# Kernel optimization log

Measured on AMD Instinct MI355X. Metric: run time of the kernel, lower is better.

## Reference

```python
import jax, jax.numpy as jnp
from jax import lax

D_MODEL = 1024
BATCH = 2
SEQ = 8192
DEPTH = 2

GRID_W = 64
CTX_LEN = 256
HEAD_DIM = 64
GQA_HEADS = 8
GQA_KV_HEADS = 2
GQA_GROUP = GQA_HEADS // GQA_KV_HEADS
NA_HEADS = 8
NA_KH = 8
NA_KW = 16
MLA_HEADS = 8
MLA_NOPE = 64
MLA_ROPE = 32
MLA_V = 64
MLA_KV_RANK = 256
N_BRANCH = 3
D_FF = 4 * D_MODEL
Q_BLOCK = 128
ROPE_THETA = 10000.0
EPS = 1e-6
IN_SIZES = (
    GQA_HEADS * HEAD_DIM,
    GQA_KV_HEADS * HEAD_DIM,
    GQA_KV_HEADS * HEAD_DIM,
    NA_HEADS * HEAD_DIM,
    NA_HEADS * HEAD_DIM,
    NA_HEADS * HEAD_DIM,
    MLA_HEADS * (MLA_NOPE + MLA_ROPE),
    MLA_KV_RANK,
    MLA_ROPE,
    N_BRANCH * D_MODEL,
)
W_IN_COLS = sum(IN_SIZES)


def rmsnorm(x, g):
    xf = x.astype(jnp.float32)
    y = xf * lax.rsqrt(jnp.mean(xf * xf, axis=-1, keepdims=True) + EPS)
    return (y * g.astype(jnp.float32)).astype(x.dtype)


def modulate(h, shift, scale):
    return h * (1 + scale) + shift


def split_cols(p):
    pts = []
    acc = 0
    for sz in IN_SIZES[:-1]:
        acc += sz
        pts.append(acc)
    return jnp.split(p, pts, axis=-1)


def axial_angles(n_tokens, rot_dim):
    t = jnp.arange(n_tokens, dtype=jnp.int32)
    row = (t // GRID_W).astype(jnp.float32)
    col = (t % GRID_W).astype(jnp.float32)
    half = rot_dim // 2
    inv_freq = ROPE_THETA ** (-jnp.arange(0, half, 2, dtype=jnp.float32) / half)
    return row[:, None] * inv_freq, col[:, None] * inv_freq


def rope_1d(x, ang):
    cos = jnp.cos(ang)[:, None, :].astype(x.dtype)
    sin = jnp.sin(ang)[:, None, :].astype(x.dtype)
    x1, x2 = jnp.split(x, 2, axis=-1)
    return jnp.concatenate([x1 * cos - x2 * sin, x2 * cos + x1 * sin], axis=-1)


def rope_axial(x, angles):
    ang_row, ang_col = angles
    xr, xc = jnp.split(x, 2, axis=-1)
    return jnp.concatenate([rope_1d(xr, ang_row), rope_1d(xc, ang_col)], axis=-1)


def sdpa_blocks(q, k, v, scale):
    b, s = q.shape[:2]
    nb = s // Q_BLOCK
    qb = jnp.swapaxes(q.reshape((b, nb, Q_BLOCK) + q.shape[2:]), 0, 1)

    def one(qblk):
        sc = jnp.einsum('bqkgd,btkd->bkgqt', qblk, k).astype(jnp.float32) * scale
        p = jax.nn.softmax(sc, axis=-1).astype(v.dtype)
        return jnp.einsum('bkgqt,btke->bqkge', p, v)

    o = lax.map(one, qb)
    return jnp.swapaxes(o, 0, 1).reshape(b, s, q.shape[2] * q.shape[3] * v.shape[-1])


def neighbourhood_attention(q, k, v, k_ctx, v_ctx, rpb):
    b, s, h, d = q.shape
    rows = s // GRID_W
    kh = min(NA_KH, rows)
    kw = NA_KW
    scale = d ** -0.5
    qg = q.reshape(b, rows, GRID_W, h, d)
    kg = k.reshape(b, rows, GRID_W, h, d)
    vg = v.reshape(b, rows, GRID_W, h, d)
    cols = jnp.arange(GRID_W, dtype=jnp.int32)
    col_start = jnp.clip(cols - kw // 2, 0, GRID_W - kw)
    col_idx = col_start[:, None] + jnp.arange(kw, dtype=jnp.int32)[None, :]
    col_bias_idx = col_idx - cols[:, None] + (NA_KW - 1)
    n_win = kh * kw

    def one(args):
        r, q_row = args
        rs = jnp.clip(r - kh // 2, 0, rows - kh)
        k_rows = lax.dynamic_slice_in_dim(kg, rs, kh, axis=1)
        v_rows = lax.dynamic_slice_in_dim(vg, rs, kh, axis=1)
        k_win = k_rows[:, :, col_idx]
        v_win = v_rows[:, :, col_idx]
        row_bias_idx = rs + jnp.arange(kh, dtype=jnp.int32) - r + (NA_KH - 1)
        bias = rpb[:, row_bias_idx][:, :, col_bias_idx]
        bias = jnp.transpose(bias, (0, 2, 1, 3))[None].astype(jnp.float32)
        s_win = jnp.einsum('bqhd,biqjhd->bhqij', q_row, k_win).astype(jnp.float32) * scale + bias
        s_ctx = jnp.einsum('bqhd,bthd->bhqt', q_row, k_ctx).astype(jnp.float32) * scale
        sc = jnp.concatenate([s_win.reshape(b, h, GRID_W, n_win), s_ctx], axis=-1)
        p = jax.nn.softmax(sc, axis=-1).astype(v.dtype)
        p_win = p[..., :n_win].reshape(b, h, GRID_W, kh, kw)
        p_ctx = p[..., n_win:]
        return (jnp.einsum('bhqij,biqjhd->bqhd', p_win, v_win)
                + jnp.einsum('bhqt,bthd->bqhd', p_ctx, v_ctx))

    o = lax.map(one, (jnp.arange(rows, dtype=jnp.int32), jnp.swapaxes(qg, 0, 1)))
    return jnp.swapaxes(o, 0, 1).reshape(b, s, h * d)


def project(h, w_in, q_norm, k_norm, kv_norm, w_uk, w_uv, ang_a, ang_m):
    b, n, _ = h.shape
    (ga_q, ga_k, ga_v, na_q, na_k, na_v, ml_q, ml_ckv, ml_kr, gates) = split_cols(h @ w_in)
    ga_q = rmsnorm(ga_q.reshape(b, n, GQA_HEADS, HEAD_DIM), q_norm)
    ga_k = rmsnorm(ga_k.reshape(b, n, GQA_KV_HEADS, HEAD_DIM), k_norm)
    ga_v = ga_v.reshape(b, n, GQA_KV_HEADS, HEAD_DIM)
    na_q = na_q.reshape(b, n, NA_HEADS, HEAD_DIM)
    na_k = na_k.reshape(b, n, NA_HEADS, HEAD_DIM)
    na_v = na_v.reshape(b, n, NA_HEADS, HEAD_DIM)
    ml_q = ml_q.reshape(b, n, MLA_HEADS, MLA_NOPE + MLA_ROPE)
    q_nope, q_rope = ml_q[..., :MLA_NOPE], ml_q[..., MLA_NOPE:]
    c_kv = rmsnorm(ml_ckv, kv_norm)
    k_nope = (c_kv @ w_uk).reshape(b, n, MLA_HEADS, MLA_NOPE)
    ml_v = (c_kv @ w_uv).reshape(b, n, MLA_HEADS, MLA_V)
    k_rope = ml_kr[:, :, None, :]
    if ang_a is not None:
        ga_q = rope_axial(ga_q, ang_a)
        ga_k = rope_axial(ga_k, ang_a)
        q_rope = rope_axial(q_rope, ang_m)
        k_rope = rope_axial(k_rope, ang_m)
    ml_q = jnp.concatenate([q_nope, q_rope], axis=-1)
    ml_k = jnp.concatenate([k_nope, jnp.broadcast_to(k_rope, (b, n, MLA_HEADS, MLA_ROPE))], axis=-1)
    gates = jax.nn.sigmoid(gates.astype(jnp.float32)).astype(h.dtype).reshape(b, n, N_BRANCH, D_MODEL)
    return {'ga_q': ga_q, 'ga_k': ga_k, 'ga_v': ga_v, 'na_q': na_q, 'na_k': na_k, 'na_v': na_v,
            'ml_q': ml_q, 'ml_k': ml_k, 'ml_v': ml_v, 'gates': gates}


def merge(ya, yb, yc, gates, w_o_gqa, w_o_na, w_o_mla, w_out):
    y = (gates[..., 0, :] * (ya @ w_o_gqa)
         + gates[..., 1, :] * (yb @ w_o_na)
         + gates[..., 2, :] * (yc @ w_o_mla))
    return y @ w_out


def parallel_mixer(h_lat, h_ctx, w_in, q_norm, k_norm, rpb, kv_norm, w_uk, w_uv,
                   w_o_gqa, w_o_na, w_o_mla, w_out, ang_a, ang_m, with_ctx):
    b, s, _ = h_lat.shape
    pl = project(h_lat, w_in, q_norm, k_norm, kv_norm, w_uk, w_uv, ang_a, ang_m)
    pc = project(h_ctx, w_in, q_norm, k_norm, kv_norm, w_uk, w_uv, None, None)
    sc_a = HEAD_DIM ** -0.5
    sc_m = (MLA_NOPE + MLA_ROPE) ** -0.5
    k_all = jnp.concatenate([pl['ga_k'], pc['ga_k']], axis=1)
    v_all = jnp.concatenate([pl['ga_v'], pc['ga_v']], axis=1)
    ya = sdpa_blocks(pl['ga_q'].reshape(b, s, GQA_KV_HEADS, GQA_GROUP, HEAD_DIM), k_all, v_all, sc_a)
    yb = neighbourhood_attention(pl['na_q'], pl['na_k'], pl['na_v'], pc['na_k'], pc['na_v'], rpb)
    mk_all = jnp.concatenate([pl['ml_k'], pc['ml_k']], axis=1)
    mv_all = jnp.concatenate([pl['ml_v'], pc['ml_v']], axis=1)
    yc = sdpa_blocks(pl['ml_q'][:, :, :, None, :], mk_all, mv_all, sc_m)
    out_lat = merge(ya, yb, yc, pl['gates'], w_o_gqa, w_o_na, w_o_mla, w_out)
    if not with_ctx:
        return out_lat, None
    bc, cl, _ = h_ctx.shape
    ca = sdpa_blocks(pc['ga_q'].reshape(bc, cl, GQA_KV_HEADS, GQA_GROUP, HEAD_DIM), pc['ga_k'], pc['ga_v'], sc_a)
    cb = sdpa_blocks(pc['na_q'][:, :, :, None, :], pc['na_k'], pc['na_v'], sc_a)
    cc = sdpa_blocks(pc['ml_q'][:, :, :, None, :], pc['ml_k'], pc['ml_v'], sc_m)
    out_ctx = merge(ca, cb, cc, pc['gates'], w_o_gqa, w_o_na, w_o_mla, w_out)
    return out_lat, out_ctx


def sq_relu_mlp(h, w1, w2):
    return jnp.square(jax.nn.relu(h @ w1)) @ w2


def setup_inputs(seed: int = 0) -> dict:
    key = jax.random.key(seed)
    ks = jax.random.split(key, 24)
    d = D_MODEL

    def nrm(k, shape, scale):
        return jax.random.normal(k, shape, jnp.float32) * scale

    def gain(k, shape):
        return 1.0 + 0.01 * jax.random.normal(k, shape, jnp.float32)

    return {
        'x': nrm(ks[0], (BATCH, SEQ, d), 1.0),
        'c': nrm(ks[1], (BATCH, d), 1.0),
        'ctx': nrm(ks[2], (BATCH, CTX_LEN, d), 1.0),
        'c_ctx': nrm(ks[3], (d,), 1.0),
        'w_mod': nrm(ks[4], (DEPTH, d, 6 * d), 0.5 * d ** -0.5),
        'b_mod': nrm(ks[5], (DEPTH, 6 * d), 0.02),
        'norm1_g': gain(ks[6], (DEPTH, d)),
        'norm2_g': gain(ks[7], (DEPTH, d)),
        'w_in': nrm(ks[8], (DEPTH, d, W_IN_COLS), d ** -0.5),
        'gqa_q_norm': gain(ks[9], (DEPTH, HEAD_DIM)),
        'gqa_k_norm': gain(ks[10], (DEPTH, HEAD_DIM)),
        'na_rpb': nrm(ks[11], (DEPTH, NA_HEADS, 2 * NA_KH - 1, 2 * NA_KW - 1), 0.1),
        'mla_kv_norm': gain(ks[12], (DEPTH, MLA_KV_RANK)),
        'mla_w_uk': nrm(ks[13], (DEPTH, MLA_KV_RANK, MLA_HEADS * MLA_NOPE), MLA_KV_RANK ** -0.5),
        'mla_w_uv': nrm(ks[14], (DEPTH, MLA_KV_RANK, MLA_HEADS * MLA_V), MLA_KV_RANK ** -0.5),
        'w_o_gqa': nrm(ks[15], (DEPTH, GQA_HEADS * HEAD_DIM, d), (GQA_HEADS * HEAD_DIM) ** -0.5),
        'w_o_na': nrm(ks[16], (DEPTH, NA_HEADS * HEAD_DIM, d), (NA_HEADS * HEAD_DIM) ** -0.5),
        'w_o_mla': nrm(ks[17], (DEPTH, MLA_HEADS * MLA_V, d), (MLA_HEADS * MLA_V) ** -0.5),
        'w_out': nrm(ks[18], (DEPTH, d, d), d ** -0.5),
        'w_mlp1': nrm(ks[19], (DEPTH, d, D_FF), d ** -0.5),
        'w_mlp2': nrm(ks[20], (DEPTH, D_FF, d), D_FF ** -0.5),
        'final_norm_g': gain(ks[21], (d,)),
    }


def reference(x, c, ctx, c_ctx, w_mod, b_mod, norm1_g, norm2_g, w_in, gqa_q_norm, gqa_k_norm,
              na_rpb, mla_kv_norm, mla_w_uk, mla_w_uv, w_o_gqa, w_o_na, w_o_mla, w_out,
              w_mlp1, w_mlp2, final_norm_g):
    s = x.shape[1]
    ang_a = axial_angles(s, HEAD_DIM)
    ang_m = axial_angles(s, MLA_ROPE)
    cond_lat = jax.nn.silu(c)
    cond_ctx = jax.nn.silu(c_ctx)[None, :]
    for l in range(DEPTH):
        with_ctx = l < DEPTH - 1
        m_lat = (cond_lat @ w_mod[l] + b_mod[l])[:, None, :]
        m_ctx = (cond_ctx @ w_mod[l] + b_mod[l])[:, None, :]
        sh1, sc1, g1, sh2, sc2, g2 = jnp.split(m_lat, 6, axis=-1)
        csh1, csc1, cg1, csh2, csc2, cg2 = jnp.split(m_ctx, 6, axis=-1)
        h_lat = modulate(rmsnorm(x, norm1_g[l]), sh1, sc1)
        h_ctx = modulate(rmsnorm(ctx, norm1_g[l]), csh1, csc1)
        a_lat, a_ctx = parallel_mixer(h_lat, h_ctx, w_in[l], gqa_q_norm[l], gqa_k_norm[l], na_rpb[l],
                                      mla_kv_norm[l], mla_w_uk[l], mla_w_uv[l], w_o_gqa[l], w_o_na[l],
# ... rest of the reference not shown
```

## Files before the change

kernel.hip:

```cpp
#include <hip/hip_runtime.h>
#include <hip/hip_cooperative_groups.h>
#include <cstdio>
#include <cstdint>
namespace cg = cooperative_groups;

#ifndef DUPMASK
#define DUPMASK 0
#endif
#ifndef N_LAUNCH_MODE
#define N_LAUNCH_MODE 1
#endif

#define LAS __attribute__((address_space(3)))
#define GAS __attribute__((address_space(1)))
typedef unsigned short bf16_t;
typedef short bf16x8 __attribute__((ext_vector_type(8)));
typedef short s16x4 __attribute__((ext_vector_type(4)));
typedef float f32x2 __attribute__((ext_vector_type(2)));
typedef float f32x4 __attribute__((ext_vector_type(4)));
typedef float f32x16 __attribute__((ext_vector_type(16)));
typedef unsigned u32x2 __attribute__((ext_vector_type(2)));
typedef unsigned u32x4 __attribute__((ext_vector_type(4)));
typedef __bf16 bf16x2_t __attribute__((ext_vector_type(2)));

constexpr int DM = 1024, SEQ = 8192, NLAT = 16384, CTXL = 256, NCTX = 512, MP = 16896, DFF = 4096;
constexpr int WIN_COLS = 6432;
constexpr int PQ_LD = 2304, PKV_LD = 1792, GATE_LD = 3072;
constexpr float EPS = 1e-6f;
constexpr float LOG2E = 1.4426950408889634f;
constexpr int NPH = 24;

constexpr size_t KiB = 1024, MiB = 1u << 20;
constexpr size_t WS_MOD = 0;
constexpr size_t WS_BAR = 512 * KiB;
constexpr size_t WS_TABA = 1 * MiB;
constexpr size_t WS_TABM = 3 * MiB;
constexpr size_t WS_XC = 4 * MiB;
constexpr size_t WS_W1T = 6 * MiB, WS_W2T = 14 * MiB, WS_WINT = 22 * MiB, WS_WUKVT = 35 * MiB, WS_WO3T = 35 * MiB + 512 * KiB, WS_WOUTT = 38 * MiB + 512 * KiB;
constexpr size_t WS_H = 40 * MiB + 512 * KiB;
constexpr size_t WS_PQ = WS_H + (size_t)MP * 1024 * 2;
constexpr size_t WS_PKV = WS_PQ + (size_t)MP * PQ_LD * 2;
constexpr size_t WS_CKV = WS_PKV + (size_t)MP * PKV_LD * 2;
constexpr size_t WS_MLAKN = WS_CKV + (size_t)MP * 256 * 2;
constexpr size_t WS_MLAV = WS_MLAKN + (size_t)MP * 512 * 2;
constexpr size_t WS_KR = WS_MLAV + (size_t)MP * 512 * 2;
constexpr size_t WS_END = WS_KR + (size_t)MP * 32 * 2;
constexpr size_t WS_GATES = WS_PKV;
constexpr size_t WS_HID = WS_PQ;
static_assert(WS_GATES + (size_t)MP * GATE_LD * 2 <= WS_KR, "gates overlay");
static_assert(WS_HID + (size_t)MP * DFF * 2 <= WS_END, "hid overlay");
static_assert(WS_END <= 256 * MiB, "workspace");

constexpr int LDS_BYTES = 147456;

__device__ __forceinline__ float bf2f(bf16_t v) { return __uint_as_float(((unsigned)v) << 16); }
__device__ __forceinline__ float bflo(unsigned w) { return __uint_as_float(w << 16); }
__device__ __forceinline__ float bfhi(unsigned w) { return __uint_as_float(w & 0xffff0000u); }
__device__ __forceinline__ unsigned pk2(float lo, float hi) { f32x2 v = {lo, hi}; bf16x2_t b = __builtin_convertvector(v, bf16x2_t); return __builtin_bit_cast(unsigned, b); }
__device__ __forceinline__ bf16_t f2bf(float f) { return (bf16_t)(pk2(f, 0.f) & 0xffffu); }
__device__ __forceinline__ float wave_sum(float v) {
    v += __int_as_float(__builtin_amdgcn_update_dpp(0, __float_as_int(v), 0xB1, 0xf, 0xf, true));
    v += __int_as_float(__builtin_amdgcn_update_dpp(0, __float_as_int(v), 0x4E, 0xf, 0xf, true));
    v += __int_as_float(__builtin_amdgcn_update_dpp(0, __float_as_int(v), 0x141, 0xf, 0xf, true));
    v += __int_as_float(__builtin_amdgcn_update_dpp(0, __float_as_int(v), 0x140, 0xf, 0xf, true));
    const float s0 = __int_as_float(__builtin_amdgcn_readlane(__float_as_int(v), 0)), s1 = __int_as_float(__builtin_amdgcn_readlane(__float_as_int(v), 16));
    const float s2 = __int_as_float(__builtin_amdgcn_readlane(__float_as_int(v), 32)), s3 = __int_as_float(__builtin_amdgcn_readlane(__float_as_int(v), 48));
    return (s0 + s1) + (s2 + s3);
}
__device__ __forceinline__ float swap_max(float m) { auto rr = __builtin_amdgcn_permlane32_swap(__float_as_uint(m), __float_as_uint(m), false, false); return fmaxf(__uint_as_float(rr[0]), __uint_as_float(rr[1])); }
__device__ __forceinline__ float swap_sum(float m) { auto rr = __builtin_amdgcn_permlane32_swap(__float_as_uint(m), __float_as_uint(m), false, false); return __uint_as_float(rr[0]) + __uint_as_float(rr[1]); }
__device__ __forceinline__ float fast_sigmoid(float x) { return fmaxf(__builtin_amdgcn_rcpf(1.f + __builtin_amdgcn_exp2f(-x * LOG2E)), 1e-30f); }

namespace pg8 {
constexpr int BM = 256, BK = 64, HALF = 128, HTB = HALF * BK * 2, STAGE_BYTES = 8 * HTB, NXCD = 8, WGM = 8;
__device__ __forceinline__ int lds_byte(int r, int c) { const int st = (r >> 4) * 2 + (c >> 5), rr = r & 15, cc = c & 31, ob = rr * 64 + cc * 2; return st * 1024 + (ob ^ (((ob >> 9) & 1) << 5)); }
__device__ __forceinline__ void stage_rc(int b, int& R, int& C) { const int st = b / 1024, sb = b % 1024, swz = sb ^ (((sb >> 9) & 1) << 5); R = (st >> 1) * 16 + swz / 64; C = (st & 1) * 32 + (swz % 64) / 2; }
__device__ __forceinline__ int perm32(int rho) { const int n = rho >> 4, i = rho & 15; return 8 * (i >> 2) + 4 * n + (i & 3); }

struct Unit { const char* a; const char* b; int nt; int kind; int pm; int pn; };

template <class Epi, class Sched>
__device__ __forceinline__ void gemm_phase(const int tid, LAS unsigned char* lds, const int lda, const int ldb, const Sched& S, const Epi& E) {
    const int wid = __builtin_amdgcn_readfirstlane(tid >> 6), lane = tid & 63, wr = wid >> 2, wc = wid & 3, fr = lane & 15, fq = lane >> 4;
    unsigned voffA[2], voffB[2];
#pragma unroll
    for (int i = 0; i < 2; ++i) { int R, C; stage_rc(tid * 16 + i * 8192, R, C); const int Rb = (R & ~31) + perm32(R & 31);
        voffA[i] = (unsigned)(R * lda + C) * 2u; voffB[i] = (unsigned)(Rb * ldb + C) * 2u; }
    const size_t kstep = (size_t)(BK * 2);
    const size_t hstepA = (size_t)HALF * lda * 2, hstepB = (size_t)HALF * ldb * 2;
    const unsigned ldsw = (unsigned)wid * 1024u;
    const int aoff = lds_byte(wr * 64 + fr, fq * 8), boff = lds_byte(wc * 32 + fr, fq * 8);
#define PG8_SA(b, h) (((b) * 2 + (h)) * HTB)
#define PG8_SB(b, h) ((4 + (b) * 2 + (h)) * HTB)
#define PG8_STAGE(bufoff, gbase, voff) do { _Pragma("unroll") for (int _i = 0; _i < 2; ++_i) \
        __builtin_amdgcn_global_load_lds((const unsigned*)((const char*)(gbase) + (voff)[_i]), (LAS unsigned*)(lds + (bufoff) + ldsw + _i * 8192), 16, 0, 0); } while (0)
#define PG8_LDA(dst, b, h) do { _Pragma("unroll") for (int m = 0; m < 4; ++m) _Pragma("unroll") for (int k = 0; k < 2; ++k) dst[m][k] = *(const LAS bf16x8*)(lds + PG8_SA(b, h) + aoff + m * 2048 + k * 1024); } while (0)
#define PG8_LDB(dst, b, h) do { _Pragma("unroll") for (int n = 0; n < 2; ++n) _Pragma("unroll") for (int k = 0; k < 2; ++k) dst[n][k] = *(const LAS bf16x8*)(lds + PG8_SB(b, h) + boff + n * 2048 + k * 1024); } while (0)
#define PG8_MMA(ai, bj, At, Bt) do { __builtin_amdgcn_s_setprio(1); _Pragma("unroll") for (int m = 0; m < 4; ++m) _Pragma("unroll") for (int n = 0; n < 2; ++n) _Pragma("unroll") for (int k = 0; k < 2; ++k) \
        acc[ai][bj][m][n] = __builtin_amdgcn_mfma_f32_16x16x32_bf16(Bt[n][k], At[m][k], acc[ai][bj][m][n], 0, 0, 0); __builtin_amdgcn_s_setprio(0); } while (0)
#define PG8_WAIT_V(n) asm volatile("s_waitcnt vmcnt(" #n ")" ::: "memory")
#define PG8_WAIT_L(n) asm volatile("s_waitcnt lgkmcnt(" #n ")" ::: "memory")
#define PG8_BAR __builtin_amdgcn_s_barrier()
#define PG8_SCHED __builtin_amdgcn_sched_barrier(0)
    Unit cur, nxt; int ui = 0;
    if (!S.next(0, cur)) return;
    f32x4 acc[2][2][4][2];
#pragma unroll
    for (int a = 0; a < 2; ++a)
#pragma unroll
        for (int b = 0; b < 2; ++b)
#pragma unroll
            for (int m = 0; m < 4; ++m)
#pragma unroll
                for (int n = 0; n < 2; ++n) acc[a][b][m][n] = (f32x4){0.f, 0.f, 0.f, 0.f};
    bf16x8 At[4][2], B0[2][2], B1[2][2];
    const char* cA = cur.a; const char* cB = cur.b;
    PG8_STAGE(PG8_SB(0, 0), cB, voffB); PG8_STAGE(PG8_SB(0, 1), cB + hstepB, voffB); PG8_STAGE(PG8_SA(0, 0), cA, voffA); PG8_STAGE(PG8_SA(0, 1), cA + hstepA, voffA);
    if (wr == 1) PG8_BAR;
    PG8_WAIT_V(2); PG8_BAR;
    PG8_STAGE(PG8_SB(1, 0), cB + kstep, voffB); PG8_STAGE(PG8_SA(1, 0), cA + kstep, voffA); PG8_STAGE(PG8_SB(1, 1), cB + hstepB + kstep, voffB);
    PG8_WAIT_V(6); PG8_BAR;
    for (;;) {
        const bool has_next = S.next(ui + 1, nxt);
        const char* nA = has_next ? nxt.a : cA; const char* nB = has_next ? nxt.b : cB;
        const int nt = cur.nt;
        for (int t = 0; t < nt; t += 2) {
            if constexpr (Epi::HOOK) { if (t == 8 || t == 16) { if (wr == 0) PG8_BAR; E.hook(acc, cur, (t >> 3) - 1, wr, wc, fr, fq); if (wr == 1) PG8_BAR; } }
            const bool last = (t == nt - 2);
            const char* a1 = cA + (size_t)(t + 1) * kstep;
            const char* a2 = last ? nA : cA + (size_t)(t + 2) * kstep; const char* b2 = last ? nB : cB + (size_t)(t + 2) * kstep;
            const char* a3 = a2 + kstep; const char* b3 = b2 + kstep;
            PG8_LDB(B0, 0, 0); PG8_LDB(B1, 0, 1); PG8_SCHED; PG8_LDA(At, 0, 0); PG8_STAGE(PG8_SA(1, 1), a1 + hstepA, voffA);
            PG8_WAIT_V(8); PG8_WAIT_L(0); PG8_BAR; PG8_MMA(0, 0, At, B0); PG8_MMA(0, 1, At, B1); PG8_BAR; PG8_SCHED;
            PG8_LDA(At, 0, 1); PG8_STAGE(PG8_SB(0, 0), b2, voffB); PG8_STAGE(PG8_SB(0, 1), b2 + hstepB, voffB); PG8_STAGE(PG8_SA(0, 0), a2, voffA);
// ... 3 lines not shown
            PG8_LDA(At, 1, 1); PG8_STAGE(PG8_SB(1, 0), b3, voffB); PG8_STAGE(PG8_SB(1, 1), b3 + hstepB, voffB); PG8_STAGE(PG8_SA(1, 0), a3, voffA);
            PG8_WAIT_V(8); PG8_WAIT_L(0); PG8_BAR; PG8_MMA(1, 0, At, B0); PG8_MMA(1, 1, At, B1); PG8_BAR; PG8_SCHED;
        }
        if (wr == 0) PG8_BAR;
        E(acc, cur, wr, wc, fr, fq);
        if (!has_next) break;
#pragma unroll
        for (int a = 0; a < 2; ++a)
#pragma unroll
            for (int b = 0; b < 2; ++b)
#pragma unroll
                for (int m = 0; m < 4; ++m)
#pragma unroll
                    for (int n = 0; n < 2; ++n) acc[a][b][m][n] = (f32x4){0.f, 0.f, 0.f, 0.f};
        cur = nxt; cA = nA; cB = nB; ++ui;
        if (wr == 1) PG8_BAR;
    }
    PG8_WAIT_V(0);
    PG8_BAR;
#undef PG8_SA
#undef PG8_SB
#undef PG8_STAGE
#undef PG8_LDA
#undef PG8_LDB
#undef PG8_MMA
#undef PG8_WAIT_V
#undef PG8_WAIT_L
#undef PG8_BAR
#undef PG8_SCHED
}

struct TileSched {
    int nM, nN, nwg, G, c; const char* A; const char* Bt; size_t atile, btile; int nt;
    int nchunk = 0, nlat_mine = 0;
    __device__ __forceinline__ void init(int nM_, int nN_, int G_, int c_, const void* A_, int lda, const void* Bt_, int ldb, int K) {
        nM = nM_; nN = nN_; nwg = nM * nN; G = G_; c = c_; A = (const char*)A_; Bt = (const char*)Bt_; atile = (size_t)BM * lda * 2; btile = (size_t)BM * ldb * 2; nt = K / BK; }
    __device__ __forceinline__ void split_ctx(int nchunk_) { nchunk = nchunk_; nlat_mine = c < nwg ? (nwg - c + G - 1) / G : 0; }
    __device__ __forceinline__ bool next(int i, Unit& u) const {
        if (nchunk > 0 && i >= nlat_mine) {
            const long s = (long)(i - nlat_mine) * G + c; if (s >= 2 * nN * nchunk) return false;
            const int chunk = (int)s % nchunk, up = (int)s / nchunk, ntc = nt / nchunk;
            u.pm = 64 + up / nN; u.pn = up % nN; u.nt = ntc; u.kind = 1 + chunk;
            u.a = A + (size_t)u.pm * atile + (size_t)chunk * ntc * (BK * 2); u.b = Bt + (size_t)u.pn * btile + (size_t)chunk * ntc * (BK * 2); return true;
        }
        const long L = (long)i * G + c; if (L >= nwg) return false;
        int wgid = (int)L; { const int q = nwg / NXCD, r = nwg % NXCD, xcd = wgid % NXCD, off = wgid / NXCD; wgid = (xcd < r ? xcd * (q + 1) : r * (q + 1) + (xcd - r) * q) + off; }
        const int nig = WGM * nN, gid = wgid / nig, fm = gid * WGM, gsz = (nM - fm) < WGM ? (nM - fm) : WGM;
        u.pm = fm + ((wgid % nig) % gsz); u.pn = (wgid % nig) / gsz;
        u.a = A + (size_t)u.pm * atile; u.b = Bt + (size_t)u.pn * btile; u.nt = nt; u.kind = 0; return true;
    }
};
__device__ __forceinline__ size_t gate_tile(int br, int pm, int pn) { return ((size_t)((br * 66 + pm) * 4 + pn)) * 65536; }
enum { EK_QKV = 0, EK_UKV, EK_GATE, EK_MERGE, EK_RES, EK_SQRELU };
template <int EK> struct Epi {
    bf16_t* o0; bf16_t* o1;
    const bf16_t* gates;
    const float* xin_lat; const float* xin_ctx; float* xout_lat; float* xout_ctx; const float* gmod; float* part;
    static constexpr bool HOOK = (EK == EK_MERGE);
    __device__ __forceinline__ void hook(f32x4 (&acc)[2][2][4][2], const Unit& u, const int seg, int wr, int wc, int fr, int fq) const {
        const int tid8 = (((wr * 4 + wc) * 64) + fq * 16 + fr) * 8;
        const GAS bf16_t* gp = (const GAS bf16_t*)gates + gate_tile(seg, u.pm, u.pn) + tid8;
        constexpr size_t NEXT = (size_t)66 * 4 * 65536;
#pragma unroll
        for (int ai = 0; ai < 2; ++ai) {
            asm volatile("" : "+v"(gp));
#pragma unroll
            for (int m = 0; m < 4; ++m) {
#pragma unroll
                for (int bj = 0; bj < 2; ++bj) {
                    const u32x4 ga = *(const GAS u32x4*)(gp + bj * 4096), gb = *(const GAS u32x4*)(gp + bj * 4096 + NEXT);
                    f32x4 r0, r1;
                    r0[0] = bflo(ga.x) * __builtin_amdgcn_rcpf(bflo(gb.x)); r0[1] = bfhi(ga.x) * __builtin_amdgcn_rcpf(bfhi(gb.x));
                    r0[2] = bflo(ga.y) * __builtin_amdgcn_rcpf(bflo(gb.y)); r0[3] = bfhi(ga.y) * __builtin_amdgcn_rcpf(bfhi(gb.y));
                    r1[0] = bflo(ga.z) * __builtin_amdgcn_rcpf(bflo(gb.z)); r1[1] = bfhi(ga.z) * __builtin_amdgcn_rcpf(bfhi(gb.z));
                    r1[2] = bflo(ga.w) * __builtin_amdgcn_rcpf(bflo(gb.w)); r1[3] = bfhi(ga.w) * __builtin_amdgcn_rcpf(bfhi(gb.w));
                    acc[ai][bj][m][0] *= r0; acc[ai][bj][m][1] *= r1;
                }
                gp += 2 * 4096;
            }
        }
    }
    __device__ __forceinline__ void operator()(f32x4 (&acc)[2][2][4][2], const Unit& u, int wr, int wc, int fr, int fq) const {
        const int row0 = u.pm * BM + wr * 64 + fr, colb = u.pn * BM + wc * 32 + 8 * fq;
        if (EK == EK_RES && u.kind > 0) {
            float* pp = part + (size_t)(u.kind - 1) * NCTX * DM - (size_t)NLAT * DM; const float* gm = gmod + 2 * 6144;
#pragma unroll
            for (int bj = 0; bj < 2; ++bj) { const int col = colb + bj * HALF; const f32x4 g0 = *(const f32x4*)(gm + col), g1 = *(const f32x4*)(gm + col + 4);
#pragma unroll
                for (int ai = 0; ai < 2; ++ai)
#pragma unroll
                    for (int m = 0; m < 4; ++m) { const size_t off = (size_t)(row0 + ai * HALF + m * 16) * DM + col;
                        *(f32x4*)(pp + off) = g0 * acc[ai][bj][m][0]; *(f32x4*)(pp + off + 4) = g1 * acc[ai][bj][m][1]; } }
            return;
        }
        if (EK == EK_RES) {
            const bool isctx = u.pm >= 64;
            const float* xi = isctx ? xin_ctx - (size_t)NLAT * DM : xin_lat; float* xo = isctx ? xout_ctx - (size_t)NLAT * DM : xout_lat;
            const float* gm = gmod + (u.pm < 32 ? 0 : (u.pm < 64 ? 1 : 2)) * 6144;
#pragma unroll
            for (int bj = 0; bj < 2; ++bj) { const int col = colb + bj * HALF; const f32x4 g0 = *(const f32x4*)(gm + col), g1 = *(const f32x4*)(gm + col + 4);
#pragma unroll
                for (int ai = 0; ai < 2; ++ai)
#pragma unroll
                    for (int m = 0; m < 4; ++m) { const size_t off = (size_t)(row0 + ai * HALF + m * 16) * DM + col;
                        const f32x4 x0 = *(const f32x4*)(xi + off), x1 = *(const f32x4*)(xi + off + 4);
                        *(f32x4*)(xo + off) = x0 + g0 * acc[ai][bj][m][0]; *(f32x4*)(xo + off + 4) = x1 + g1 * acc[ai][bj][m][1]; } }
            return;
        }
        bf16_t* base; int ld, col0 = colb;
        if (EK == EK_QKV) { if (u.pn < 7) { base = o0; ld = PQ_LD; if (u.pn >= 4) col0 = colb + 512; } else { base = o1; ld = PKV_LD; col0 = colb - 7 * BM; } }
        else if (EK == EK_UKV) { if (u.pn < 2) { base = o0; ld = 512; } else { base = o1; ld = 512; col0 = colb - 512; } }
        else if (EK == EK_GATE) { base = o0; ld = GATE_LD; }
        else if (EK == EK_MERGE) { base = o0; ld = DM; }
        else { base = o0; ld = DFF; }
#pragma unroll
        for (int ai = 0; ai < 2; ++ai)
#pragma unroll
            for (int m = 0; m < 4; ++m) { const int row = row0 + ai * HALF + m * 16; bf16_t* rowp = base + (size_t)row * ld + col0;
#pragma unroll
                for (int bj = 0; bj < 2; ++bj) { f32x4 v0 = acc[ai][bj][m][0], v1 = acc[ai][bj][m][1];
                    if (EK == EK_GATE) {
#pragma unroll
                        for (int e = 0; e < 4; ++e) { v0[e] = fast_sigmoid(v0[e]); v1[e] = fast_sigmoid(v1[e]); } }
                    if (EK == EK_SQRELU) {
#pragma unroll
                        for (int e = 0; e < 4; ++e) { const float a = fmaxf(v0[e], 0.f), b = fmaxf(v1[e], 0.f); v0[e] = a * a; v1[e] = b * b; } }
                    if (EK == EK_MERGE) { const u32x4 g = *(const u32x4*)(gates + gate_tile(2, u.pm, u.pn) + (size_t)((ai * 4 + m) * 2 + bj) * 4096 + ((((wr * 4 + wc) * 64) + fq * 16 + fr) * 8));
                        v0[0] *= bflo(g.x); v0[1] *= bfhi(g.x); v0[2] *= bflo(g.y); v0[3] *= bfhi(g.y); v1[0] *= bflo(g.z); v1[1] *= bfhi(g.z); v1[2] *= bflo(g.w); v1[3] *= bfhi(g.w); }
                    u32x4 w; w.x = pk2(v0[0], v0[1]); w.y = pk2(v0[2], v0[3]); w.z = pk2(v1[0], v1[1]); w.w = pk2(v1[2], v1[3]);
                    if (EK == EK_GATE) *(u32x4*)(o0 + gate_tile(u.pn >> 2, u.pm, u.pn & 3) + (size_t)((ai * 4 + m) * 2 + bj) * 4096 + ((((wr * 4 + wc) * 64) + fq * 16 + fr) * 8)) = w;
                    else *(u32x4*)(rowp + bj * HALF) = w; } }
    }
};
}

__device__ __forceinline__ int crow(int r, int hi) { return (r & 3) + 8 * (r >> 2) + 4 * hi; }
__device__ __forceinline__ float max3f(float a, float b, float c) { return fmaxf(fmaxf(a, b), c); }
__device__ __forceinline__ s16x4 vtr(const LAS unsigned char* p) { return __builtin_bit_cast(s16x4, __builtin_amdgcn_ds_read_tr16_b64_v4i16((LAS s16x4*)p)); }

template <int DK, bool NA>
__device__ __forceinline__ void attn_unit(const int tid, LAS unsigned char* lds,
        const bf16_t* __restrict__ q, bf16_t* o,
        const bf16_t* __restrict__ kbase, const bf16_t* __restrict__ vbase, const bf16_t* __restrict__ krbase,
        const int row_lat, const int row_ctx, int n_lat, float c, const float* __restrict__ rpb, int r0, int rs0, const bool nomax = false) {
    constexpr int KP = DK * 2 + 16, VP = 192, KBUF = 64 * KP, VBUF = 64 * VP, ND = DK / 16;
    constexpr bool VPF = false, KPF = false; constexpr int qld = PQ_LD, old_ = PQ_LD, kld = (DK == 96) ? 512 : PKV_LD, vld = kld;
    const int lane = tid & 63, r32 = lane & 31, hi = lane >> 5, wid = __builtin_amdgcn_readfirstlane(tid >> 6);
    LAS unsigned char* Ks = lds; LAS unsigned char* Vs = lds + 2 * KBUF;
    LAS float* rp = (LAS float*)(lds + 2 * KBUF + 2 * VBUF) + 64;
    const int NT = n_lat + 4;
    const int lkey = tid >> 3, lpart = tid & 7, lkey2 = tid >> 3, lpart2 = tid & 7;
    const unsigned kdst = lkey * KP + lpart * 16, vdst = lkey * VP + lpart * 16, k2dst = lkey2 * KP + 128 + lpart2 * 8;
    u32x4 kregA, vregA, kregB, vregB; u32x2 kreg2A, kreg2B;
#define ATT_LOADK(t, kreg, kreg2) do { const int tk_ = (t); const int rr_ = (tk_ < n_lat) ? row_lat + tk_ * 64 : row_ctx + (tk_ - n_lat) * 64; \
        kreg = *(const u32x4*)(kbase + (size_t)(rr_ + lkey) * kld + lpart * 8); \
        if (DK == 96) kreg2 = *(const u32x2*)(krbase + (size_t)(rr_ + lkey2) * 32 + lpart2 * 4); } while (0)
#define ATT_LOADV(t, vreg) do { const int tv_ = (t); const int rr_ = (tv_ < n_lat) ? row_lat + tv_ * 64 : row_ctx + (tv_ - n_lat) * 64; \
        vreg = *(const u32x4*)(vbase + (size_t)(rr_ + lkey) * vld + lpart * 8); } while (0)
#define ATT_STOREK(buf, kreg, kreg2) do { *(LAS u32x4*)(Ks + (buf) * KBUF + kdst) = kreg; if (DK == 96) *(LAS u32x2*)(Ks + (buf) * KBUF + k2dst) = kreg2; } while (0)
#define ATT_STOREV(buf, vreg) do { *(LAS u32x4*)(Vs + (buf) * VBUF + vdst) = vreg; } while (0)
#define ATT_MFMA __builtin_amdgcn_mfma_f32_32x32x16_bf16
#define ATT_KLOAD(kbuf) do { const LAS unsigned char* Kb_ = Ks + (kbuf) * KBUF + kaddr; \
        _Pragma("unroll") for (int d0 = 0; d0 < ND; ++d0) { kf[d0][0] = *(const LAS bf16x8*)(Kb_ + d0 * 32); kf[d0][1] = *(const LAS bf16x8*)(Kb_ + 32 * KP + d0 * 32); } } while (0)
#define ATT_QK(P0, P1, kbuf, INIT) do { if (!KPF) ATT_KLOAD(kbuf); \
        _Pragma("unroll") for (int d0 = 0; d0 < ND; ++d0) { \
            if (d0 == 0) { P0 = ATT_MFMA(kf[0][0], qf[0], INIT, 0, 0, 0); P1 = ATT_MFMA(kf[0][1], qf[0], INIT, 0, 0, 0); } \
// ... 343 lines not shown
                    for (int pass = 0; pass < 2; ++pass) {
                        bf16_t* p = pass == 0 ? pq + lane * 8 : pkv + (lane & 15) * 8;
                        const float* gp = (pass == 0 ? qn : kn) + l8 * 8;
                        const u32x4 w = *(const u32x4*)p; const f32x4 g0 = *(const f32x4*)gp, g1 = *(const f32x4*)(gp + 4);
                        float v[8] = {bflo(w.x), bfhi(w.x), bflo(w.y), bfhi(w.y), bflo(w.z), bfhi(w.z), bflo(w.w), bfhi(w.w)};
                        float ss = 0.f;
#pragma unroll
                        for (int e = 0; e < 8; ++e) ss += v[e] * v[e];
                        ss += __int_as_float(__builtin_amdgcn_update_dpp(0, __float_as_int(ss), 0xB1, 0xf, 0xf, true));
                        ss += __int_as_float(__builtin_amdgcn_update_dpp(0, __float_as_int(ss), 0x4E, 0xf, 0xf, true));
                        ss += __int_as_float(__builtin_amdgcn_update_dpp(0, __float_as_int(ss), 0x141, 0xf, 0xf, true));
                        const float rstd = rsqrtf(ss * (1.f / 64.f) + EPS);
                        float o[8];
#pragma unroll
                        for (int e = 0; e < 8; ++e) { const float y = v[e] * rstd * (e < 4 ? g0[e & 3] : g1[e & 3]);
                            const float pr = __int_as_float(__builtin_amdgcn_update_dpp(0, __float_as_int(y), 0x4E, 0xf, 0xf, true));
                            o[e] = (lane & 2) ? y * csa[e][0] + pr * csa[e][1] : y * csa[e][0] - pr * csa[e][1]; }
                        u32x4 ow; ow.x = pk2(o[0], o[1]); ow.y = pk2(o[2], o[3]); ow.z = pk2(o[4], o[5]); ow.w = pk2(o[6], o[7]);
                        if (pass == 0 || lane < 16) *(u32x4*)p = ow;
                    }
                    f32x2 csm[4];
                    { const f32x4* tp = (const f32x4*)(TABM + (size_t)t * 16 + (l8 >> 2) * 8 + (l8 & 1) * 4);
#pragma unroll
                      for (int e = 0; e < 2; ++e) { const f32x4 c2 = lat ? tp[e] : (f32x4){1.f, 0.f, 1.f, 0.f}; csm[2 * e] = (f32x2){c2[0], c2[1]}; csm[2 * e + 1] = (f32x2){c2[2], c2[3]}; } }
#pragma unroll
                    for (int pass = 0; pass < 2; ++pass) {
                        bf16_t* p = pass == 0 ? pq + 1536 + (lane >> 3) * 96 + 64 + l8 * 4 : pkv + 1536 + l8 * 4;
                        const u32x2 w = *(const u32x2*)p; const float v[4] = {bflo(w.x), bfhi(w.x), bflo(w.y), bfhi(w.y)}; float o[4];
#pragma unroll
                        for (int e = 0; e < 4; ++e) { const float pr = __int_as_float(__builtin_amdgcn_update_dpp(0, __float_as_int(v[e]), 0x4E, 0xf, 0xf, true));
                            o[e] = (lane & 2) ? v[e] * csm[e][0] + pr * csm[e][1] : v[e] * csm[e][0] - pr * csm[e][1]; }
                        u32x2 ow; ow.x = pk2(o[0], o[1]); ow.y = pk2(o[2], o[3]);
                        if (pass == 0) *(u32x2*)p = ow; else if (lane < 8) *(u32x2*)(KR + (size_t)row * 32 + l8 * 4) = ow;
                    }
                    { const u32x2 w = *(const u32x2*)(pkv + 1280 + lane * 4); const float v0 = bflo(w.x), v1 = bfhi(w.x), v2 = bflo(w.y), v3 = bfhi(w.y);
                      const float ss = wave_sum(v0 * v0 + v1 * v1 + v2 * v2 + v3 * v3); const float rstd = rsqrtf(ss * (1.f / 256.f) + EPS);
                      const f32x4 g = *(const f32x4*)(kvn + lane * 4); u32x2 o; o.x = pk2(v0 * rstd * g[0], v1 * rstd * g[1]); o.y = pk2(v2 * rstd * g[2], v3 * rstd * g[3]);
                      *(u32x2*)(CKV + (size_t)row * 256 + lane * 4) = o; }
                }
            } else if (sp == 3) {
                pg8::TileSched S; S.init(nMfull, 4, G, bid, CKV, 256, WUKVT, 256, 256);
                pg8::Epi<pg8::EK_UKV> E{}; E.o0 = MLAKN; E.o1 = MLAV;
                pg8::gemm_phase(tid, lds, 256, 256, S, E);
            } else if (sp == 4) {
                const int total = 1536 + (l == 0 ? 48 : 0);
                const float c64 = 0.125f * LOG2E, c96 = 0.10206207261596577f * LOG2E;
                bool gqa_nomax; { float gqm = 0.f, gkm = 0.f; const float* qn_ = AIN(9) + l * 64; const float* kn_ = AIN(10) + l * 64;
                    for (int i = 0; i < 64; ++i) { gqm = fmaxf(gqm, fabsf(qn_[i])); gkm = fmaxf(gkm, fabsf(kn_[i])); }
                    gqa_nomax = (11.8f * gqm * gkm < 40.f); }
                for (int u = (DUPMASK && rep2) ? 512 + bid : bid; u < ((DUPMASK && rep2) ? 1024 : total); u += G) {
                    int tidu = tid; asm volatile("" : "+v"(tidu));
                    if (u < 512) {
                        const int xcd = u & 7, within = u >> 3, combo = xcd >> 1, b = combo >> 1, kvh = combo & 1, sub = (xcd & 1) * 64 + within, h = kvh * 4 + (sub >> 5), qb = sub & 31;
                        bf16_t* qp = PQ + ((size_t)b * SEQ + qb * 256) * PQ_LD + h * 64;
                        attn_unit<64, false>(tidu, lds, qp, qp, PKV + kvh * 64, PKV + 128 + kvh * 64, nullptr, b * SEQ, NLAT + b * CTXL, 128, c64, nullptr, 0, 0, gqa_nomax);
                    } else if (u < 1024) {
                        const int idx = u - 512, xcd = idx & 7, within = idx >> 3, combo = xcd * 2 + (within >> 5), b = combo >> 3, h = combo & 7, qb = within & 31;
                        bf16_t* qp = PQ + ((size_t)b * SEQ + qb * 256) * PQ_LD;
                        attn_unit<96, false>(tidu, lds, qp + 1536 + h * 96, qp + 1024 + h * 64, MLAKN + h * 64, MLAV + h * 64, KR, b * SEQ, NLAT + b * CTXL, 128, c96, nullptr, 0, 0);
                    } else if (u < 1536) {
                        const int idx = u - 1024, h = idx & 7, within = idx >> 3, b = within >> 5, rg = within & 31;
                        const int r0 = rg * 4, rs0 = min(max(r0 - 4, 0), 120), rse = min(max(r0 - 1, 0), 120) + 8;
                        bf16_t* qp = PQ + ((size_t)b * SEQ + rg * 256) * PQ_LD + 512 + h * 64;
                        attn_unit<64, true>(tidu, lds, qp, qp, PKV + 256 + h * 64, PKV + 768 + h * 64, nullptr, b * SEQ + rs0 * 64, NLAT + b * CTXL, rse - rs0, c64,
                                            AIN(11) + (size_t)(l * 8 + h) * 465, r0, rs0);
                    } else {
                        const int j = u - 1536, ty = j >> 4, b = (j >> 3) & 1, h = j & 7;
                        const int rowc = NLAT + b * CTXL;
                        bf16_t* qp = PQ + (size_t)rowc * PQ_LD;
                        if (ty == 0) { const int kvh = h >> 2;
                            attn_unit<64, false>(tidu, lds, qp + h * 64, qp + h * 64, PKV + kvh * 64, PKV + 128 + kvh * 64, nullptr, 0, rowc, 0, c64, nullptr, 0, 0);
                        } else if (ty == 1) {
                            attn_unit<64, false>(tidu, lds, qp + 512 + h * 64, qp + 512 + h * 64, PKV + 256 + h * 64, PKV + 768 + h * 64, nullptr, 0, rowc, 0, c64, nullptr, 0, 0);
                        } else {
                            attn_unit<96, false>(tidu, lds, qp + 1536 + h * 96, qp + 1024 + h * 64, MLAKN + h * 64, MLAV + h * 64, KR, 0, rowc, 0, c96, nullptr, 0, 0);
                        }
                    }
                }
            } else if (sp == 5) {
                pg8::TileSched S; S.init(nMpost, 12, G, bid, H, DM, WINT + (size_t)3584 * DM, DM, DM);
                pg8::Epi<pg8::EK_GATE> E{}; E.o0 = GATES;
                pg8::gemm_phase(tid, lds, DM, DM, S, E);
            } else if (sp == 6) {
                pg8::TileSched S; S.init(nMpost, 4, G, bid, PQ, PQ_LD, WO3T, 1536, 1536);
                pg8::Epi<pg8::EK_MERGE> E{}; E.o0 = H; E.gates = GATES;
                pg8::gemm_phase(tid, lds, PQ_LD, 1536, S, E);
                if (l == 0) { int G2 = gridDim.x, b2 = blockIdx.x, t2 = threadIdx.x, z2 = 0; asm volatile("" : "+s"(G2), "+s"(b2), "+v"(t2), "+s"(z2));
                    if (G2 >= 64 && b2 >= 8) convert_weights(a, z2, 1, (LAS float*)lds, G2 - 8, b2 - 8, t2, 1); }
            } else if (sp == 7) {
                pg8::TileSched S; S.init(64, 4, G, bid, H, DM, WOUTT, DM, DM); if (l == 0) S.split_ctx(8);
                pg8::Epi<pg8::EK_RES> E{}; E.xin_lat = xlat_in; E.xin_ctx = xctx_in; E.xout_lat = a.out; E.xout_ctx = XC; E.gmod = modl + 2 * DM; E.part = PART;
                pg8::gemm_phase(tid, lds, DM, DM, S, E);
            } else if (sp == 8) {
                norm_mod(a.out, l == 0 ? AIN(2) : XC, nMpost * 256, AIN(7) + l * DM, modl, 3, 4, H, G, bid, tid, PART, l == 0 ? 8 : 0, XC);
            } else if (sp == 9) {
                pg8::TileSched S; S.init(nMpost, 16, G, bid, H, DM, W1T, DM, DM);
                pg8::Epi<pg8::EK_SQRELU> E{}; E.o0 = HID;
                pg8::gemm_phase(tid, lds, DM, DM, S, E);
                if (l == 0) { int G2 = gridDim.x, b2 = blockIdx.x, t2 = threadIdx.x, z2 = 0; asm volatile("" : "+s"(G2), "+s"(b2), "+v"(t2), "+s"(z2));
                    if (G2 >= 64 && b2 >= 32) convert_weights(a, z2, 1, (LAS float*)lds, G2 - 32, b2 - 32, t2, 2); }
            } else {
                pg8::TileSched S; S.init(64, 4, G, bid, HID, DFF, W2T, DFF, DFF); if (l == 0) S.split_ctx(16);
                pg8::Epi<pg8::EK_RES> E{}; E.xin_lat = a.out; E.xin_ctx = XC; E.xout_lat = a.out; E.xout_ctx = XC; E.gmod = modl + 5 * DM; E.part = PART;
                pg8::gemm_phase(tid, lds, DFF, DFF, S, E);
            }
        }
        if (DUPMASK) {
            bool dup = false;
            if (ph == 0) dup = (DUPMASK & 1);
            else if (ph < NPH - 1) { const int l_ = (ph - 1) / 11, sp_ = (ph - 1) % 11; dup = ((DUPMASK >> (1 + sp_)) & 1) && sp_ != 2 && sp_ != 10 && !(sp_ == 7 && l_ == 1); }
            if (dup && !rep2) { rep2 = true; --ph; } else rep2 = false;
        }
    }
}

extern "C" void kernel_launch(void* const* d_in, const int* in_sizes, int n_in, void* d_out, int out_size, void* d_ws, size_t ws_size, hipStream_t stream) {
    static int grid = 0;
    if (grid == 0) {
        if (n_in != 22 || ws_size < WS_END) { fprintf(stderr, "kernel_launch: unexpected n_in %d / ws %zu\n", n_in, ws_size); grid = -1; return; }
        int dev = 0, cus = 0, per_cu = 0;
        hipGetDevice(&dev); hipDeviceGetAttribute(&cus, hipDeviceAttributeMultiprocessorCount, dev);
        if (hipFuncSetAttribute((const void*)fwd, hipFuncAttributeMaxDynamicSharedMemorySize, LDS_BYTES) != hipSuccess) { fprintf(stderr, "kernel_launch: hipFuncSetAttribute failed\n"); grid = -1; return; }
        if (hipOccupancyMaxActiveBlocksPerMultiprocessor(&per_cu, (const void*)fwd, 512, LDS_BYTES) != hipSuccess || per_cu < 1) { fprintf(stderr, "kernel_launch: occupancy query gave %d\n", per_cu); per_cu = 1; }
        (void)hipGetLastError();
        grid = cus * 1;
    }
    if (grid < 0) return;
    Args a{};
    for (int i = 0; i < 22; ++i) a.in[i] = (const float*)d_in[i];
    a.out = (float*)d_out; a.ws = (unsigned char*)d_ws;
#if N_LAUNCH_MODE == 1
    a.ph_lo = 0; a.ph_hi = NPH;
    void* args[] = {&a};
    hipError_t e = hipLaunchCooperativeKernel((const void*)fwd, dim3(grid), dim3(512), args, LDS_BYTES, stream);
    if (e != hipSuccess) fprintf(stderr, "cooperative launch failed: %s (grid %d)\n", hipGetErrorString(e), grid);
#else
    for (int ph = 0; ph < NPH; ++ph) { a.ph_lo = ph; a.ph_hi = ph + 1; hipLaunchKernelGGL(fwd, dim3(grid), dim3(512), LDS_BYTES, stream, a); }
#endif
}
```

Baseline: 3.189 ms.

## Split context-row merge GEMM along K with partial sums reduced by weight-convert blocks

In layer 0 with a 256-block grid, the context-token part of the merge projection GEMM is split three ways along K. Each split writes gated fp32 partials to a new workspace region. The 24 blocks that do merge tiles signal an atomic counter when done. The remaining blocks run the weight conversion, wait on that counter, then sum the three partials into the bf16 H buffer for context rows. This aims to balance load across more blocks in the tail of phase 6, at the cost of extra fp32 traffic and a spin-wait handshake.

```diff
diff --git a/kernel.hip b/kernel.hip
--- a/kernel.hip
+++ b/kernel.hip
@@ -49,7 +49,8 @@
 constexpr size_t WS_HID = WS_PQ;
 static_assert(WS_GATES + (size_t)MP * GATE_LD * 2 <= WS_KR, "gates overlay");
 static_assert(WS_HID + (size_t)MP * DFF * 2 <= WS_END, "hid overlay");
-static_assert(WS_END <= 256 * MiB, "workspace");
+constexpr size_t WS_MPART = 249 * MiB;
+static_assert(WS_END <= WS_MPART && WS_MPART + 6 * MiB <= 256 * MiB, "workspace");
 
 constexpr int LDS_BYTES = 147456;
 
@@ -219,6 +220,20 @@
     }
     __device__ __forceinline__ void operator()(f32x4 (&acc)[2][2][4][2], const Unit& u, int wr, int wc, int fr, int fq) const {
         const int row0 = u.pm * BM + wr * 64 + fr, colb = u.pn * BM + wc * 32 + 8 * fq;
+        if (EK == EK_MERGE && u.kind > 0) {
+            float* pp = part + (size_t)(u.kind - 1) * NCTX * DM - (size_t)NLAT * DM;
+            const bf16_t* gb = gates + gate_tile(u.kind - 1, u.pm, u.pn) + ((((wr * 4 + wc) * 64) + fq * 16 + fr) * 8);
+#pragma unroll
+            for (int ai = 0; ai < 2; ++ai)
+#pragma unroll
+                for (int m = 0; m < 4; ++m)
+#pragma unroll
+                    for (int bj = 0; bj < 2; ++bj) { const u32x4 g = *(const u32x4*)(gb + (size_t)((ai * 4 + m) * 2 + bj) * 4096); const size_t off = (size_t)(row0 + ai * HALF + m * 16) * DM + colb + bj * HALF;
+                        f32x4 v0 = acc[ai][bj][m][0], v1 = acc[ai][bj][m][1];
+                        v0[0] *= bflo(g.x); v0[1] *= bfhi(g.x); v0[2] *= bflo(g.y); v0[3] *= bfhi(g.y); v1[0] *= bflo(g.z); v1[1] *= bfhi(g.z); v1[2] *= bflo(g.w); v1[3] *= bfhi(g.w);
+                        *(f32x4*)(pp + off) = v0; *(f32x4*)(pp + off + 4) = v1; }
+            return;
+        }
         if (EK == EK_RES && u.kind > 0) {
             float* pp = part + (size_t)(u.kind - 1) * NCTX * DM - (size_t)NLAT * DM; const float* gm = gmod + 2 * 6144;
 #pragma unroll
@@ -728,11 +743,24 @@
                 pg8::Epi<pg8::EK_GATE> E{}; E.o0 = GATES;
                 pg8::gemm_phase(tid, lds, DM, DM, S, E);
             } else if (sp == 6) {
-                pg8::TileSched S; S.init(nMpost, 4, G, bid, PQ, PQ_LD, WO3T, 1536, 1536);
-                pg8::Epi<pg8::EK_MERGE> E{}; E.o0 = H; E.gates = GATES;
+                const bool msplit = (l == 0 && G == 256);
+                pg8::TileSched S; S.init(msplit ? 64 : nMpost, 4, G, bid, PQ, PQ_LD, WO3T, 1536, 1536); if (msplit) S.split_ctx(3);
+                pg8::Epi<pg8::EK_MERGE> E{}; E.o0 = H; E.gates = GATES; E.part = (float*)(ws + WS_MPART);
                 pg8::gemm_phase(tid, lds, PQ_LD, 1536, S, E);
                 if (l == 0) { int G2 = gridDim.x, b2 = blockIdx.x, t2 = threadIdx.x, z2 = 0; asm volatile("" : "+s"(G2), "+s"(b2), "+v"(t2), "+s"(z2));
-                    if (G2 >= 64 && b2 >= 8) convert_weights(a, z2, 1, (LAS float*)lds, G2 - 8, b2 - 8, t2, 1); }
+                    if (G2 == 256) {
+                        unsigned* mc = (unsigned*)(ws + WS_BAR) + 64;
+                        if (b2 < 24) { asm volatile("s_waitcnt vmcnt(0)" ::: "memory"); __syncthreads();
+                            if (t2 == 0) { __builtin_amdgcn_fence(__ATOMIC_RELEASE, "agent"); asm volatile("s_waitcnt vmcnt(0)" ::: "memory"); __hip_atomic_fetch_add(mc, 1u, __ATOMIC_RELAXED, __HIP_MEMORY_SCOPE_AGENT); } }
+                        else { convert_weights(a, z2, 1, (LAS float*)lds, G2 - 24, b2 - 24, t2, 1);
+                            if (t2 == 0) { unsigned sp_ = 0; while (__hip_atomic_load(mc, __ATOMIC_RELAXED, __HIP_MEMORY_SCOPE_AGENT) < 24u) { __builtin_amdgcn_s_sleep(2); if (++sp_ > (1u << 22)) break; }
+                                __builtin_amdgcn_fence(__ATOMIC_ACQUIRE, "agent"); asm volatile("s_waitcnt vmcnt(0)" ::: "memory"); }
+                            __syncthreads();
+                            const float* mp = (const float*)(a.ws + WS_MPART); bf16_t* Hc = (bf16_t*)(a.ws + WS_H);
+                            for (int r = b2 - 24; r < NCTX; r += G2 - 24) { const size_t o = (size_t)r * DM + t2 * 2;
+                                const f32x2 p0 = *(const f32x2*)(mp + o), p1 = *(const f32x2*)(mp + (size_t)NCTX * DM + o), p2 = *(const f32x2*)(mp + (size_t)2 * NCTX * DM + o);
+                                *(unsigned*)(Hc + (size_t)(NLAT + r) * DM + t2 * 2) = pk2(p0[0] + p1[0] + p2[0], p0[1] + p1[1] + p2[1]); } }
+                    } else if (G2 >= 64 && b2 >= 8) convert_weights(a, z2, 1, (LAS float*)lds, G2 - 8, b2 - 8, t2, 1); }
             } else if (sp == 7) {
                 pg8::TileSched S; S.init(64, 4, G, bid, H, DM, WOUTT, DM, DM); if (l == 0) S.split_ctx(8);
                 pg8::Epi<pg8::EK_RES> E{}; E.xin_lat = xlat_in; E.xin_ctx = xctx_in; E.xout_lat = a.out; E.xout_ctx = XC; E.gmod = modl + 2 * DM; E.part = PART;
```

Result: no change. 3.198 ms (median of 2 runs) (+0.3%).
